# Kernel optimization log

Measured on AMD Instinct MI355X. Metric: run time of the kernel, lower is better.

Reference implementation:

```python
"""Hybrid decoder trunk: DEPTH layers of a Griffin-style gated parallel mixer block
(LongNet dilated sliding-window attention + HGRN2 gated linear recurrence), wrapped
in a Conformer-style macaron pair of half-step SwiGLU FFNs, with a per-layer
cross-attention sub-layer into a fixed memory, and a final RMSNorm.

Inputs:
  x          (BATCH, SEQ, D_MODEL) float32   residual stream
  mem        (BATCH, N_MEM, D_MODEL) float32 memory tokens
  positions  (BATCH, SEQ) int32              token positions for rotary
  weights    stacked over layers with a leading DEPTH axis
Output:
  (BATCH, SEQ, D_MODEL) float32
"""
import jax, jax.numpy as jnp
from jax import lax

D_MODEL = 1024
BATCH = 4
SEQ = 4096
DEPTH = 2

N_MEM = 256
ATT_GROUPS = ((128, 1), (512, 4), (2048, 16))
N_ATT_GROUPS = len(ATT_GROUPS)
ATT_HEADS = 4
ATT_HEAD_DIM = 128
ATT_WIDTH = ATT_HEADS * ATT_HEAD_DIM
Q_BLOCK = 128
HGRN_EXPAND = 128
HGRN_WIDTH = D_MODEL
HGRN_HEADS = HGRN_WIDTH // HGRN_EXPAND
HGRN_CHUNK = 64
D_FF = 2816
X_HEADS = 4
X_HEAD_DIM = D_MODEL // X_HEADS
ROPE_THETA = 10000.0
EPS = 1e-6
IN_SIZES = (N_ATT_GROUPS * ATT_WIDTH,) * 3 + (HGRN_WIDTH,) * 4 + (D_MODEL,) * 2
N_IN = sum(IN_SIZES)


def rms_norm(x, g):
    xf = x.astype(jnp.float32)
    y = xf * lax.rsqrt(jnp.mean(xf * xf, axis=-1, keepdims=True) + EPS)
    return (y * g.astype(jnp.float32)).astype(x.dtype)


def swiglu(h, w_gu, w_down):
    gate, up = jnp.split(h @ w_gu, 2, axis=-1)
    return (jax.nn.silu(gate) * up) @ w_down


def rope_tables(positions, dim, dtype):
    inv_freq = ROPE_THETA ** (-jnp.arange(0, dim, 2, dtype=jnp.float32) / dim)
    ang = positions.astype(jnp.float32)[..., None] * inv_freq
    cos = jnp.cos(ang)[:, :, None, None, :].astype(dtype)
    sin = jnp.sin(ang)[:, :, None, None, :].astype(dtype)
    return cos, sin


def apply_rope(x, cos, sin):
    x1, x2 = jnp.split(x, 2, axis=-1)
    return jnp.concatenate([x1 * cos - x2 * sin, x2 * cos + x1 * sin], axis=-1)


def dilated_attention(q, k, v):
    """Causal LongNet-style mixture of dilations.
    q,k,v: (B,T,G,H,dh). Group g query at t attends keys t - j*d_g, j=0..window_g/d_g
    (gathered by stride). Head slot h of all groups is merged by weighting each group's
    output with its softmax denominator (i.e. a joint softmax over the union of keys).
    Returns (B,T,H*dh)."""
    B, T, G, H, dh = q.shape
    n_blk = T // Q_BLOCK
    scale = dh ** -0.5
    k_groups = [k[:, :, gi] for gi in range(G)]
    v_groups = [v[:, :, gi] for gi in range(G)]

    def block(b):
        t0 = b * Q_BLOCK
        tq = t0 + jnp.arange(Q_BLOCK)
        q_blk = lax.dynamic_slice_in_dim(q, t0, Q_BLOCK, axis=1)
        outs, lses = [], []
        for gi, (window, dil) in enumerate(ATT_GROUPS):
            j = jnp.arange(window // dil + 1)
            idx = tq[:, None] - dil * j[None, :]
            valid = idx >= 0
            idx = jnp.maximum(idx, 0)
            k_sel = k_groups[gi][:, idx]
            v_sel = v_groups[gi][:, idx]
            s = jnp.einsum('bqhd,bqjhd->bqhj', q_blk[:, :, gi], k_sel,
                           preferred_element_type=jnp.float32) * scale
            s = jnp.where(valid[None, :, None, :], s, -jnp.inf)
            m = jnp.max(s, axis=-1, keepdims=True)
            p = jnp.exp(s - m)
            den = jnp.sum(p, axis=-1)
            o = jnp.einsum('bqhj,bqjhd->bqhd', p, v_sel.astype(jnp.float32)) / den[..., None]
            outs.append(o)
            lses.append(m[..., 0] + jnp.log(den))
        w = jax.nn.softmax(jnp.stack(lses, axis=-1), axis=-1)
        o = jnp.einsum('bqhgd,bqhg->bqhd', jnp.stack(outs, axis=-2), w)
        return o.astype(q.dtype)

    o = lax.map(block, jnp.arange(n_blk))
    return o.transpose(1, 0, 2, 3, 4).reshape(B, T, H * dh)


def hgrn2_recurrence(q, f_logit, i, lb):
    """HGRN2 chunkwise: f = lb + (1-lb)*sigmoid(f_logit), S_t = diag(f_t) S_{t-1} + (1-f_t) i_t^T,
    o_t = S_t^T q_t. q,f_logit,i: (B,T,H,N); lb: (H*N,). Returns (B,T,H,N) float32."""
    B, T, H, N = q.shape
    C = HGRN_CHUNK
    NC = T // C
    lb = lb.reshape(H, N).astype(jnp.float32)
    f = lb + (1.0 - lb) * jax.nn.sigmoid(f_logit.astype(jnp.float32))
    g = jnp.log(f)
    k = 1.0 - f
    qs = q.astype(jnp.float32) * (N ** -0.5)

    def to_chunks(a):
        return a.reshape(B, NC, C, H, a.shape[-1]).transpose(1, 0, 3, 2, 4)

    causal = jnp.tril(jnp.ones((C, C), dtype=bool))

    def step(S, inp):
        qc, kc, vc, gc = inp
        b = jnp.cumsum(gc, axis=2)
        diff = b[:, :, :, None, :] - b[:, :, None, :, :]
        decay = jnp.exp(jnp.where(causal[:, :, None], diff, -jnp.inf))
        A = jnp.einsum('bhtn,bhsn,bhtsn->bhts', qc, kc, decay)
        o = (jnp.einsum('bhts,bhsv->bhtv', A, vc)
             + jnp.einsum('bhtn,bhnv->bhtv', qc * jnp.exp(b), S))
        b_last = b[:, :, -1:, :]
        S = (jnp.exp(b_last[:, :, 0, :])[..., None] * S
             + jnp.einsum('bhsn,bhsv->bhnv', kc * jnp.exp(b_last - b), vc))
        return S, o

    S0 = jnp.zeros((B, H, N, i.shape[-1]), jnp.float32)
    _, o = lax.scan(step, S0, (to_chunks(qs), to_chunks(k),
                               to_chunks(i.astype(jnp.float32)), to_chunks(g)))
    return o.transpose(1, 0, 3, 2, 4).reshape(B, T, H, -1)


def cross_attention(h, mem_n, wq, wkv, wo):
    B, T, _ = h.shape
    M = mem_n.shape[1]
    q = (h @ wq).reshape(B, T, X_HEADS, X_HEAD_DIM)
    k, v = jnp.split(mem_n @ wkv, 2, axis=-1)
    k = k.reshape(B, M, X_HEADS, X_HEAD_DIM)
    v = v.reshape(B, M, X_HEADS, X_HEAD_DIM)
    s = jnp.einsum('bthd,bmhd->bhtm', q, k, preferred_element_type=jnp.float32) * (X_HEAD_DIM ** -0.5)
    p = jax.nn.softmax(s, axis=-1)
    o = jnp.einsum('bhtm,bmhd->bthd', p, v.astype(jnp.float32)).astype(h.dtype)
    return o.reshape(B, T, X_HEADS * X_HEAD_DIM) @ wo


def setup_inputs(seed: int = 0) -> dict:
    key = jax.random.key(seed)
    ks = iter(jax.random.split(key, 32))
    f32 = jnp.float32

    def w(shape, fan_in):
        return jax.random.normal(next(ks), shape, f32) * (fan_in ** -0.5)

    def gain(shape):
        return 1.0 + 0.02 * jax.random.normal(next(ks), shape, f32)

    L = DEPTH
    return {
        "x": jax.random.normal(next(ks), (BATCH, SEQ, D_MODEL), f32),
        "mem": jax.random.normal(next(ks), (BATCH, N_MEM, D_MODEL), f32),
        "positions": jnp.broadcast_to(jnp.arange(SEQ, dtype=jnp.int32), (BATCH, SEQ)),
        "ffn1_norm": gain((L, D_MODEL)),
        "ffn1_w_gu": w((L, D_MODEL, 2 * D_FF), D_MODEL),
        "ffn1_w_down": w((L, D_FF, D_MODEL), D_FF),
        "mix_norm": gain((L, D_MODEL)),
        "w_in": w((L, D_MODEL, N_IN), D_MODEL),
        "hgrn_lower_bounds": 0.1 * jax.random.normal(next(ks), (L, HGRN_WIDTH), f32),
        "hgrn_head_norm": gain((L, HGRN_WIDTH)),
        "w_att_branch": w((L, ATT_WIDTH, D_MODEL), ATT_WIDTH),
        "w_hgrn_branch": w((L, HGRN_WIDTH, D_MODEL), HGRN_WIDTH),
        "w_mix_out": w((L, D_MODEL, D_MODEL), D_MODEL),
        "xattn_norm": gain((L, D_MODEL)),
        "mem_norm": gain((L, D_MODEL)),
        "xattn_wq": w((L, D_MODEL, X_HEADS * X_HEAD_DIM), D_MODEL),
        "xattn_wkv": w((L, D_MODEL, 2 * X_HEADS * X_HEAD_DIM), D_MODEL),
        "xattn_wo": w((L, X_HEADS * X_HEAD_DIM, D_MODEL), X_HEADS * X_HEAD_DIM),
        "ffn2_norm": gain((L, D_MODEL)),
        "ffn2_w_gu": w((L, D_MODEL, 2 * D_FF), D_MODEL),
        "ffn2_w_down": w((L, D_FF, D_MODEL), D_FF),
        "final_norm": gain((D_MODEL,)),
    }


def reference(x, mem, positions, ffn1_norm, ffn1_w_gu, ffn1_w_down, mix_norm, w_in,
              hgrn_lower_bounds, hgrn_head_norm, w_att_branch, w_hgrn_branch, w_mix_out,
              xattn_norm, mem_norm, xattn_wq, xattn_wkv, xattn_wo,
              ffn2_norm, ffn2_w_gu, ffn2_w_down, final_norm):
    B, T, _ = x.shape
    cos, sin = rope_tables(positions, ATT_HEAD_DIM, x.dtype)
    lb_p = jax.nn.softmax(hgrn_lower_bounds.astype(jnp.float32), axis=0)
    lb_all = jnp.cumsum(lb_p, axis=0) - lb_p[0]
    split_at = [sum(IN_SIZES[:n]) for n in range(1, len(IN_SIZES))]

    for l in range(DEPTH):
        x = x + 0.5 * swiglu(rms_norm(x, ffn1_norm[l]), ffn1_w_gu[l], ffn1_w_down[l])

        h = rms_norm(x, mix_norm[l])
        z = h @ w_in[l]
        q_a, k_a, v_a, q_b, f_b, i_b, og_b, gate_a, gate_b = jnp.split(z, split_at, axis=-1)
        att_shape = (B, T, N_ATT_GROUPS, ATT_HEADS, ATT_HEAD_DIM)
        q_a = apply_rope(q_a.reshape(att_shape), cos, sin)
        k_a = apply_rope(k_a.reshape(att_shape), cos, sin)
        v_a = v_a.reshape(att_shape)
        y_a = dilated_attention(q_a, k_a, v_a) @ w_att_branch[l]

        hg_shape = (B, T, HGRN_HEADS, HGRN_EXPAND)
        o_b = hgrn2_recurrence(q_b.reshape(hg_shape), f_b.reshape(hg_shape),
                               i_b.reshape(hg_shape), lb_all[l])
        o_b = rms_norm(o_b, hgrn_head_norm[l].reshape(HGRN_HEADS, HGRN_EXPAND))
        o_b = o_b.reshape(B, T, HGRN_WIDTH).astype(x.dtype) * jax.nn.silu(og_b)
        y_b = o_b @ w_hgrn_branch[l]

        merged = jax.nn.sigmoid(gate_a) * y_a + jax.nn.sigmoid(gate_b) * y_b
        x = x + merged @ w_mix_out[l]

        x = x + cross_attention(rms_norm(x, xattn_norm[l]), rms_norm(mem, mem_norm[l]),
                                xattn_wq[l], xattn_wkv[l], xattn_wo[l])

        x = x + 0.5 * swiglu(rms_norm(x, ffn2_norm[l]), ffn2_w_gu[l], ffn2_w_down[l])

    return rms_norm(x, final_norm)
```

## Files before the change

kernel.hip:

```cpp
#include <hip/hip_runtime.h>
#include <hip/hip_cooperative_groups.h>
#include <cstdio>
#include <cstdint>
namespace cg = cooperative_groups;
namespace pg8 {
#define PG8_LAS __attribute__((address_space(3)))
typedef unsigned short bf16_t;
typedef short bf16x8 __attribute__((ext_vector_type(8)));
typedef float f32x4 __attribute__((ext_vector_type(4)));
typedef unsigned u32x4 __attribute__((ext_vector_type(4)));
constexpr int BM = 256, BK = 64, HALF = 128, HTB = HALF * BK * 2  , STAGE_BYTES = 8 * HTB, NXCD = 8, WGM = 8;

__host__ __device__ __forceinline__ int lds_byte(int r, int c) { const int st = (r >> 4) * 2 + (c >> 5), rr = r & 15, cc = c & 31, ob = rr * 64 + cc * 2; return st * 1024 + (ob ^ (((ob >> 9) & 1) << 5)); }
__host__ __device__ __forceinline__ void stage_rc(int b, int& R, int& C) { const int st = b / 1024, sb = b % 1024, swz = sb ^ (((sb >> 9) & 1) << 5); R = (st >> 1) * 16 + swz / 64; C = (st & 1) * 32 + (swz % 64) / 2; }
__host__ __device__ __forceinline__ int perm32(int rho) { const int n = rho >> 4, i = rho & 15; return 8 * (i >> 2) + 4 * n + (i & 3); }

struct Unit { int pm, pn; };
struct Gemm { const bf16_t* A; const bf16_t* Bt; int M, N, K, lda, ldb; };

struct StaticOrder {
    int nM, nN, nwg, G, c;
    __host__ __device__ void init(int M, int N, int G_, int c_) { nM = M / BM; nN = N / BM; nwg = nM * nN; G = G_; c = c_; }
    __host__ __device__ bool next(int i, Unit& u) const {
        const long L = (long)i * G + c; if (L >= nwg) return false;
// ... 258 lines not shown
                    float r[8];
#pragma unroll
                    for (int q = 0; q < 4; ++q) {
                        const float a0 = acc[ai][bj][m][q >> 1][(q & 1) * 2], a1 = acc[ai][bj][m][q >> 1][(q & 1) * 2 + 1];
                        r[2 * q] = sigmoidf_(lo16(gv[q])) * a0 + (ADD ? lo16(pv[q]) : 0.f);
                        r[2 * q + 1] = sigmoidf_(hi16(gv[q])) * a1 + (ADD ? hi16(pv[q]) : 0.f);
                    }
                    u32x4 w; w.x = pk2(r[0], r[1]); w.y = pk2(r[2], r[3]); w.z = pk2(r[4], r[5]); w.w = pk2(r[6], r[7]);
                    *(u32x4*)mp = w;
                }
            }
    }
};

template <class Epi>
DI void run_gemm(LAS unsigned char* lds, const bf16* A, int lda, const bf16* Bt, int ldb, int Mr, int N, int K, int G, int c, const Epi& E) {
    pg8::Gemm g{A, Bt, Mr, N, K, lda, ldb}; pg8::StaticOrder S; S.init(Mr, N, G, c);
    pg8::gemm_phase<Epi, pg8::StaticOrder, true, true>(lds, g, S, E);
}

DI void conv_item(const float* W, int K, int Nsrc, int srcoff, int Nout, bool GU, const float* gain, bf16* WT, LAS float* scr, int item, int lane) {
    const int nblk = Nout / 32, kb = item / nblk, nb = item % nblk, k0 = 64 * kb, n0 = 32 * nb;
    const int src0 = srcoff + (GU ? (((n0 & 255) >> 7) * DFF + 128 * (n0 >> 8) + (n0 & 127)) : n0);
#pragma unroll 8
    for (int i = 0; i < 32; ++i) { const int kk = 2 * i + (lane >> 5); const float g = gain ? gain[k0 + kk] : 1.0f;
        scr[kk * 33 + (lane & 31)] = W[(size_t)(k0 + kk) * Nsrc + src0 + (lane & 31)] * g; }
    asm volatile("s_waitcnt lgkmcnt(0)" ::: "memory");
    const int c = lane & 7;
#pragma unroll
    for (int j = 0; j < 4; ++j) { const int n = (lane >> 3) + 8 * j; const LAS float* s = scr + (8 * c) * 33 + n;
        u32x4 o; o.x = pk2(s[0 * 33], s[1 * 33]); o.y = pk2(s[2 * 33], s[3 * 33]); o.z = pk2(s[4 * 33], s[5 * 33]); o.w = pk2(s[6 * 33], s[7 * 33]);
        *(u32x4*)(WT + (size_t)(n0 + n) * K + k0 + 8 * c) = o; }
    asm volatile("s_waitcnt lgkmcnt(0)" ::: "memory");
}

struct Args { const void* in[22]; float* out; unsigned char* ws; };

template <int SET> DI void conv_weights(const Args& a, LAS unsigned char* L, int gw, int NGW, int wave, int lane) {
    LAS float* scr = (LAS float*)(L + wave * 16384);
    unsigned char* ws = a.ws;
    int it = gw;
#define CONV(l_, idx, K_, Ns_, so_, No_, GU_, gidx, dst_) { const float* Wp = (const float*)a.in[idx] + (size_t)(l_) * (K_) * (Ns_); const float* gp = (gidx) >= 0 ? (const float*)a.in[(gidx) >= 0 ? (gidx) : 0] + (size_t)(l_) * (K_) : nullptr; \
        const int nitems = ((K_) / 64) * ((No_) / 32); for (; it < nitems; it += NGW) conv_item(Wp, K_, Ns_, so_, No_, GU_, gp, (bf16*)(ws + (dst_)), scr, it, lane); it -= nitems; }
    if (SET == 0) {
        CONV(0, 4, D, 2 * DFF, 0, 2 * DFF, true, 3, W_GU1)
        CONV(0, 5, DFF, D, 0, D, false, -1, W_DN1)
        CONV(0, 7, D, 10752, 0, 10752, false, 6, W_IN)
        CONV(0, 10, 512, D, 0, D, false, -1, W_AB)
        CONV(0, 11, D, D, 0, D, false, -1, W_HB)
// ... 127 lines not shown
        bf16x8 pf[5];
#pragma unroll
        for (int pp = 0; pp < 5; ++pp) { u32x4 pw; pw.x = pk2(s[2 * pp][0], s[2 * pp][1]); pw.y = pk2(s[2 * pp][2], s[2 * pp][3]); pw.z = pk2(s[2 * pp + 1][0], s[2 * pp + 1][1]); pw.w = pk2(s[2 * pp + 1][2], s[2 * pp + 1][3]); pf[pp] = mk8(pw); }
        f32x4 o[8];
#pragma unroll
        for (int dt = 0; dt < 8; ++dt) { o[dt] = (f32x4){0.f, 0.f, 0.f, 0.f};
            const int dh = 16 * dt + fr, sw = (2 * dt + (fr >> 3)) & 7;
            const LAS unsigned char* va = VL + dh * VSTR + 32 * tw + ((fq ^ sw) << 3); const LAS unsigned char* vb2 = VL + dh * VSTR + 32 * tw + (((fq + 4) ^ sw) << 3);
#pragma unroll
            for (int pp = 0; pp < 5; ++pp) { const s16x4 lo = *(const LAS s16x4*)(va + 64 * pp), hi = *(const LAS s16x4*)(vb2 + 64 * pp);
                const bf16x8 vb = __builtin_shufflevector(lo, hi, 0, 1, 2, 3, 4, 5, 6, 7); o[dt] = MFMA16(pf[pp], vb, o[dt]); }
        }
        const float inv = 1.0f / den, lse = mx + __logf(den);
#pragma unroll
        for (int e = 0; e < 4; ++e) { const float iq = __shfl(inv, 4 * fq + e);
            bf16* op = OG + (size_t)(tokbase + ((u0 + 16 * wid + 4 * fq + e) << dsh)) * 1536 + colq + fr;
#pragma unroll
            for (int dt = 0; dt < 8; ++dt) op[16 * dt] = (bf16)f2bf(o[dt][e] * iq); }
        if (lane < 16) LSE[tq * 12 + g * 4 + h] = lse;
    }
}

DI void merge_phase(const bf16* OG, const float* LSE, bf16* AO, int gtid, int NGT) {
    for (int idx = gtid; idx < M * 64; idx += NGT) {
        const int tok = idx >> 6, h = (idx >> 4) & 3, c = idx & 15;
        const float l0 = LSE[(size_t)tok * 12 + h], l1 = LSE[(size_t)tok * 12 + 4 + h], l2 = LSE[(size_t)tok * 12 + 8 + h];
        const float mx = fmaxf(l0, fmaxf(l1, l2)); float w0 = __expf(l0 - mx), w1 = __expf(l1 - mx), w2 = __expf(l2 - mx); const float inv = 1.0f / (w0 + w1 + w2); w0 *= inv; w1 *= inv; w2 *= inv;
        const bf16* p = OG + (size_t)tok * 1536 + h * 128 + 8 * c;
        const u32x4 a = *(const u32x4*)p, b = *(const u32x4*)(p + 512), d = *(const u32x4*)(p + 1024); u32x4 o;
#pragma unroll
        for (int q = 0; q < 4; ++q) o[q] = pk2(w0 * lo16(a[q]) + w1 * lo16(b[q]) + w2 * lo16(d[q]), w0 * hi16(a[q]) + w1 * hi16(b[q]) + w2 * hi16(d[q]));
        *(u32x4*)(AO + (size_t)tok * 512 + h * 128 + 8 * c) = o;
    }
}

DI void xattn_stage_vt(LAS unsigned char* VL, const bf16* memVT, int b, int h, int hh, int tid) {
#pragma unroll
    for (int i = 0; i < 8; ++i) { const int p = tid + 512 * i, dhr = p >> 5, c = p & 31;
        const u32x4 x = *(const u32x4*)(memVT + (size_t)(h * 256 + 128 * hh + dhr) * MROWS + b * NMEM + 8 * c);
        u32x2 lo, hi; lo.x = x.x; lo.y = x.y; hi.x = x.z; hi.y = x.w;
        *(LAS u32x2*)(VL + vt_off(dhr, 2 * c)) = lo; *(LAS u32x2*)(VL + vt_off(dhr, 2 * c + 1)) = hi; }
}
DI void xattn_phase(LAS unsigned char* L, const bf16* Qx, const bf16* memK, const bf16* memVT, bf16* Ox, int G, int bid, int tid) {
    const int wid = __builtin_amdgcn_readfirstlane(tid >> 6), lane = tid & 63, fr = lane & 15, fq = lane >> 4;
    LAS unsigned char* KL = L; LAS unsigned char* VL = L + KL_BYTES;
    for (int unit = bid; unit < 512; unit += G) {
        const int j = unit & 31, h = (unit >> 5) & 3, b = unit >> 7;
        const int tok0 = b * T + 128 * j; const size_t tq = (size_t)(tok0 + 16 * wid + fr);
        bf16x8 qf[8];
#pragma unroll
        for (int k = 0; k < 8; ++k) qf[k] = *(const bf16x8*)(Qx + tq * D + h * 256 + 32 * k + 8 * fq);
        f32x4 s[16];
#pragma unroll
        for (int kt = 0; kt < 16; ++kt) s[kt] = (f32x4){0.f, 0.f, 0.f, 0.f};
#pragma unroll
// ... 32 lines not shown
            if (hh == 1) { __syncthreads(); xattn_stage_vt(VL, memVT, b, h, 1, tid); __syncthreads(); }
            f32x4 o[8];
#pragma unroll
            for (int dt = 0; dt < 8; ++dt) { o[dt] = (f32x4){0.f, 0.f, 0.f, 0.f};
                const int dh = 16 * dt + fr, sw = (2 * dt + (fr >> 3)) & 7;
                const LAS unsigned char* va = VL + dh * VSTR + ((fq ^ sw) << 3); const LAS unsigned char* vb2 = VL + dh * VSTR + (((fq + 4) ^ sw) << 3);
#pragma unroll
                for (int pp = 0; pp < 8; ++pp) { const s16x4 lo = *(const LAS s16x4*)(va + 64 * pp), hi = *(const LAS s16x4*)(vb2 + 64 * pp);
                    const bf16x8 vb = __builtin_shufflevector(lo, hi, 0, 1, 2, 3, 4, 5, 6, 7); o[dt] = MFMA16(pf[pp], vb, o[dt]); }
            }
#pragma unroll
            for (int e = 0; e < 4; ++e) { bf16* op = Ox + (size_t)(tok0 + 16 * wid + 4 * fq + e) * D + h * 256 + 128 * hh + fr;
#pragma unroll
                for (int dt = 0; dt < 8; ++dt) op[16 * dt] = (bf16)f2bf(o[dt][e] * iq[e]); }
        }
    }
}

constexpr int H1_QA = 0, H1_KA = 64 * 272, H1_VT = 2 * 64 * 272, H1_TOT = H1_VT + 128 * 144;
template <bool DRY> DI void hgrn1_phase(LAS unsigned char* L, bf16* Z2, const float* lbraw, int layer, float* DEC, unsigned long long* OI, int G, int bid, int tid) {
    const int wid = __builtin_amdgcn_readfirstlane(tid >> 6), lane = tid & 63, fr = lane & 15, fq = lane >> 4;
    const int n = tid & 127, rg = tid >> 7, tt = wid & 3, vh = wid >> 2;
    LAS float* TOT = (LAS float*)(L + H1_TOT);
    for (int unit = bid; unit < 2048; unit += G) {
        const int c = unit & 63, h = (unit >> 6) & 7, b = unit >> 9, tok0 = b * T + 64 * c, ch = h * 128 + n;
        float lbv = 0.f;
        if (layer > 0) { const float e0 = lbraw[ch], e1 = lbraw[D + ch]; lbv = 1.0f / (1.0f + expf(e0 - e1)); }
        float q[16], cs[16], kg[16]; unsigned short vr[16];
        bf16* base = Z2 + (size_t)(tok0 + 16 * rg) * NH2 + ch;
#pragma unroll
        for (int r = 0; r < 16; ++r) { const bf16* p = base + (size_t)r * NH2; q[r] = bf2f(p[0]); cs[r] = bf2f(p[1024]); vr[r] = p[2048]; }
        float run = 0.f;
#pragma unroll
        for (int r = 0; r < 16; ++r) { const float fl = cs[r]; const float sg = __builtin_amdgcn_rcpf(1.0f + __expf(-fl)); const float f = lbv + (1.0f - lbv) * sg;
            kg[r] = (1.0f - lbv) * (1.0f - sg); run += __logf(f); cs[r] = run; }
        asm volatile("s_waitcnt vmcnt(0)" ::: "memory");
        TOT[rg * 128 + n] = run;
        __syncthreads();
        const float t0 = TOT[n], t1 = TOT[128 + n], t2 = TOT[256 + n], t3 = TOT[384 + n];
        const float off = rg == 0 ? 0.f : (rg == 1 ? t0 : (rg == 2 ? t0 + t1 : t0 + t1 + t2));
        const float bmid = t0 + t1, blast = (t0 + t1) + (t2 + t3);
        const float qscale = 0.08838834764831845f;
        float kh[16];
#pragma unroll
        for (int r = 0; r < 16; ++r) { const float bt = off + cs[r]; const float qs = q[r] * qscale; const int row = 16 * rg + r;
            if (!DRY) base[(size_t)r * NH2] = (bf16)f2bf(qs * __expf(bt));
            *(LAS unsigned short*)(L + H1_QA + row * 272 + n * 2) = (unsigned short)f2bf(qs * __expf(bt - bmid));
            *(LAS unsigned short*)(L + H1_KA + row * 272 + n * 2) = (unsigned short)f2bf(kg[r] * __expf(bmid - bt));
            kh[r] = kg[r] * __expf(blast - bt); }
        u32x4 k0, k1, v0, v1;
#pragma unroll
        for (int qd = 0; qd < 4; ++qd) { k0[qd] = pk2(kh[2 * qd], kh[2 * qd + 1]); k1[qd] = pk2(kh[8 + 2 * qd], kh[9 + 2 * qd]);
            v0[qd] = (unsigned)vr[2 * qd] | ((unsigned)vr[2 * qd + 1] << 16); v1[qd] = (unsigned)vr[8 + 2 * qd] | ((unsigned)vr[9 + 2 * qd] << 16); }
        bf16* slot = Z2 + (size_t)(tok0 + (n >> 1)) * NH2 + h * 128 + (n & 1) * 64 + 16 * rg;
        if (!DRY) { *(u32x4*)(slot + 1024) = k0; *(u32x4*)(slot + 1024 + 8) = k1;
        *(u32x4*)(slot + 2048) = v0; *(u32x4*)(slot + 2048 + 8) = v1; }
        *(LAS u32x4*)(L + H1_VT + n * 144 + 32 * rg) = v0; *(LAS u32x4*)(L + H1_VT + n * 144 + 32 * rg + 16) = v1;
        if (!DRY && rg == 0) DEC[(size_t)unit * 128 + n] = __expf(blast);
        __syncthreads();
// ... 1 lines not shown
#pragma unroll
        for (int k4 = 0; k4 < 4; ++k4) bq[k4] = *(const LAS bf16x8*)(L + H1_QA + (16 * tt + fr) * 272 + (32 * k4 + 8 * fq) * 2);
        f32x4 at[4];
#pragma unroll
        for (int st = 0; st < 4; ++st) { at[st] = (f32x4){0.f, 0.f, 0.f, 0.f};
            if (st <= tt) {
#pragma unroll
                for (int k4 = 0; k4 < 4; ++k4) { const bf16x8 av = *(const LAS bf16x8*)(L + H1_KA + (16 * st + fr) * 272 + (32 * k4 + 8 * fq) * 2); at[st] = MFMA16(av, bq[k4], at[st]); }
                if (st == tt) {
#pragma unroll
                    for (int e = 0; e < 4; ++e) if (4 * fq + e > fr) at[st][e] = 0.f; }
            } }
        bf16x8 pf[2];
#pragma unroll
        for (int pp = 0; pp < 2; ++pp) { u32x4 pw; pw.x = pk2(at[2 * pp][0], at[2 * pp][1]); pw.y = pk2(at[2 * pp][2], at[2 * pp][3]); pw.z = pk2(at[2 * pp + 1][0], at[2 * pp + 1][1]); pw.w = pk2(at[2 * pp + 1][2], at[2 * pp + 1][3]); pf[pp] = mk8(pw); }
#pragma unroll
        for (int vi = 0; vi < 4; ++vi) { const int vt = 4 * vh + vi; f32x4 o = (f32x4){0.f, 0.f, 0.f, 0.f};
#pragma unroll
            for (int pp = 0; pp < 2; ++pp) { const LAS unsigned char* vp = L + H1_VT + (16 * vt + fr) * 144 + (32 * pp + 4 * fq) * 2;
                const s16x4 lo = *(const LAS s16x4*)vp, hi = *(const LAS s16x4*)(vp + 32);
                const bf16x8 vb = __builtin_shufflevector(lo, hi, 0, 1, 2, 3, 4, 5, 6, 7); o = MFMA16(vb, pf[pp], o); }
            if (!DRY) OI[((size_t)(unit * 4 + tt) * 8 + vt) * 64 + lane] = (unsigned long long)pk2(o[0], o[1]) | ((unsigned long long)pk2(o[2], o[3]) << 32);
            }
    }
}

constexpr int H2_BUF = 36352, H2_KHT = 17408, H2_DEC = 35840;
template <bool DRY> DI void hgrn2_phase(LAS unsigned char* L, bf16* Z2, const float* DEC, const unsigned long long* OI, int bh2, int tid) {
    const int wv = __builtin_amdgcn_readfirstlane(tid >> 6), lane = tid & 63, fr = lane & 15, fq = lane >> 4;
    const int bh = bh2 >> 1, w = 4 * (bh2 & 1) + (wv & 3); const bool cw = wv < 4;
    const int b = bh >> 3, h = bh & 7, unit0 = bh * 64, vcol = 16 * w + fr;
    u32x4 sq[2], sk[2]; f32x4 sd = (f32x4){0.f, 0.f, 0.f, 0.f};
#define H2_LOAD(cc) do { const int tok0_ = b * T + 64 * (cc); _Pragma("unroll") for (int i = 0; i < 2; ++i) { const int p = tid + 512 * i, row = p >> 4, cb = p & 15; \
        const bf16* rp = Z2 + (size_t)(tok0_ + row) * NH2 + h * 128 + 8 * cb; sq[i] = *(const u32x4*)rp; sk[i] = *(const u32x4*)(rp + 1024); } \
        if (tid < 32) sd = *(const f32x4*)(DEC + (size_t)(unit0 + (cc)) * 128 + 4 * tid); } while (0)
#define H2_WRITE(bi) do { LAS unsigned char* B_ = L + (bi) * H2_BUF; _Pragma("unroll") for (int i = 0; i < 2; ++i) { const int p = tid + 512 * i, row = p >> 4, cb = p & 15; \
        *(LAS u32x4*)(B_ + row * 272 + 16 * cb) = sq[i]; *(LAS u32x4*)(B_ + H2_KHT + (2 * row + (cb >> 3)) * 144 + 16 * (cb & 7)) = sk[i]; } \
        if (tid < 32) *(LAS f32x4*)(B_ + H2_DEC + 16 * tid) = sd; } while (0)
#define H2_PRIV(cc, VT_, OI_) do { const int tok0_ = b * T + 64 * (cc); \
        const bf16* vp_ = Z2 + (size_t)(tok0_ + (vcol >> 1)) * NH2 + 2048 + h * 128 + (vcol & 1) * 64 + 8 * fq; VT_[0] = *(const u32x4*)vp_; VT_[1] = *(const u32x4*)(vp_ + 32); \
        _Pragma("unroll") for (int tt_ = 0; tt_ < 4; ++tt_) OI_[tt_] = OI[((size_t)((unit0 + (cc)) * 4 + tt_) * 8 + w) * 64 + lane]; } while (0)
    u32x4 vtf[2]; unsigned long long oi[4];
    H2_LOAD(0); H2_WRITE(0); H2_PRIV(0, vtf, oi);
    f32x4 S[8];
#pragma unroll
    for (int nt = 0; nt < 8; ++nt) S[nt] = (f32x4){0.f, 0.f, 0.f, 0.f};
    __syncthreads();
    for (int c = 0; c < 64; ++c) {
        LAS unsigned char* Bc = L + (c & 1) * H2_BUF;
        asm volatile("" : "+v"(vtf[0]), "+v"(vtf[1]), "+v"(oi[0]), "+v"(oi[1]), "+v"(oi[2]), "+v"(oi[3]));
        u32x4 nvt[2]; unsigned long long noi[4];
        const int cn = c + 1 < 64 ? c + 1 : c;
        H2_LOAD(cn); H2_PRIV(cn, nvt, noi);
        if (cw) {
        bf16x8 qa[4][4];
#pragma unroll
        for (int tt = 0; tt < 4; ++tt)
#pragma unroll
            for (int np = 0; np < 4; ++np) { const LAS unsigned char* qp = Bc + (16 * tt + fr) * 272 + (32 * np + 4 * fq) * 2;
                const s16x4 lo = *(const LAS s16x4*)qp, hi = *(const LAS s16x4*)(qp + 32); qa[tt][np] = __builtin_shufflevector(lo, hi, 0, 1, 2, 3, 4, 5, 6, 7); }
        bf16x8 sb[4];
#pragma unroll
        for (int np = 0; np < 4; ++np) { u32x4 pw; pw.x = pk2(S[2 * np][0], S[2 * np][1]); pw.y = pk2(S[2 * np][2], S[2 * np][3]); pw.z = pk2(S[2 * np + 1][0], S[2 * np + 1][1]); pw.w = pk2(S[2 * np + 1][2], S[2 * np + 1][3]); sb[np] = mk8(pw); }
        f32x4 o[4];
#pragma unroll
        for (int tt = 0; tt < 4; ++tt) { const unsigned lo = (unsigned)oi[tt], hi = (unsigned)(oi[tt] >> 32); o[tt] = (f32x4){lo16(lo), hi16(lo), lo16(hi), hi16(hi)}; }
#pragma unroll
        for (int np = 0; np < 4; ++np)
#pragma unroll
            for (int tt = 0; tt < 4; ++tt) o[tt] = MFMA16(sb[np], qa[tt][np], o[tt]);
        const int tok0 = b * T + 64 * c;
        if (!DRY) {
#pragma unroll
            for (int tt = 0; tt < 4; ++tt) *(unsigned long long*)(Z2 + (size_t)(tok0 + 16 * tt + fr) * NH2 + h * 128 + 16 * w + 4 * fq) = (unsigned long long)pk2(o[tt][0], o[tt][1]) | ((unsigned long long)pk2(o[tt][2], o[tt][3]) << 32);
        } else { asm volatile("" :: "v"(o[0]), "v"(o[1]), "v"(o[2]), "v"(o[3])); }
        bf16x8 ka[8][2];
#pragma unroll
        for (int nt = 0; nt < 8; ++nt)
#pragma unroll
            for (int ks = 0; ks < 2; ++ks) ka[nt][ks] = *(const LAS bf16x8*)(Bc + H2_KHT + (16 * nt + fr) * 144 + (32 * ks + 8 * fq) * 2);
#pragma unroll
        for (int nt = 0; nt < 8; ++nt) { const f32x4 dv = *(const LAS f32x4*)(Bc + H2_DEC + (16 * nt + 4 * fq) * 4); S[nt] = S[nt] * dv; }
#pragma unroll
        for (int ks = 0; ks < 2; ++ks)
#pragma unroll
            for (int nt = 0; nt < 8; ++nt) S[nt] = MFMA16(ka[nt][ks], mk8(vtf[ks]), S[nt]);
        }
        if (c + 1 < 64) H2_WRITE((c + 1) & 1);
        vtf[0] = nvt[0]; vtf[1] = nvt[1];
#pragma unroll
        for (int i = 0; i < 4; ++i) oi[i] = noi[i];
        LBAR();
    }
#undef H2_LOAD
#undef H2_WRITE
#undef H2_PRIV
}
DI void hgrn3_phase(bf16* Z2, const float* gain, int gtid, int NGT) {
    for (int idx = gtid; idx < M * 8 * 16; idx += NGT) {
        const int j = idx & 15, item = idx >> 4, h = item & 7, tok = item >> 3;
        const bf16* op = Z2 + (size_t)tok * NH2 + h * 128 + 8 * j; bf16* gp = Z2 + (size_t)tok * NH2 + 3072 + h * 128 + 8 * j;
        const u32x4 ov = *(const u32x4*)op, gv = *(const u32x4*)gp;
        const f32x4 g0 = *(const f32x4*)(gain + h * 128 + 8 * j), g1 = *(const f32x4*)(gain + h * 128 + 8 * j + 4);
        float of[8], gf[8]; float ss = 0.f;
#pragma unroll
        for (int q = 0; q < 4; ++q) { of[2 * q] = lo16(ov[q]); of[2 * q + 1] = hi16(ov[q]); gf[2 * q] = lo16(gv[q]); gf[2 * q + 1] = hi16(gv[q]); ss += of[2 * q] * of[2 * q] + of[2 * q + 1] * of[2 * q + 1]; }
        ss = row16_sum(ss);
        const float rstd = __builtin_amdgcn_rsqf(ss * (1.0f / 128.0f) + EPS);
        float r[8];
#pragma unroll
        for (int q = 0; q < 8; ++q) { const float gn = q < 4 ? g0[q & 3] : g1[q & 3]; r[q] = of[q] * rstd * gn * (gf[q] * __builtin_amdgcn_rcpf(1.0f + __expf(-gf[q]))); }
        u32x4 w; w.x = pk2(r[0], r[1]); w.y = pk2(r[2], r[3]); w.z = pk2(r[4], r[5]); w.w = pk2(r[6], r[7]);
        *(u32x4*)gp = w;
    }
}

#define XB_TMO      128
#define XB_XCNT(j)  (256  + 64 * (j))
#define XB_XSUB(j)  (1280 + 64 * (j))
#define XB_XGEN(j)  (2304 + 64 * (j))
#define XB_TOP      3328
#define XB_TOPGEN   3392
#define XCD_BAR_WORDS 3456
#define XB_SPIN_CAP (1u << 18)

__device__ __forceinline__ unsigned xb_ld(unsigned* p)              { return __hip_atomic_load(p, __ATOMIC_RELAXED, __HIP_MEMORY_SCOPE_AGENT); }
__device__ __forceinline__ unsigned xb_add(unsigned* p, unsigned v) { return __hip_atomic_fetch_add(p, v, __ATOMIC_RELAXED, __HIP_MEMORY_SCOPE_AGENT); }
__device__ __forceinline__ unsigned xb_xcc_id() { return (unsigned)__builtin_amdgcn_s_getreg((3 << 11) | 20) & 0xFu; }
#define XB_SPIN(cond, bar) do { unsigned _sp = 0; while (cond) { __builtin_amdgcn_s_sleep(1); \
    if ((++_sp & 255u) == 0u) { if (xb_ld(&(bar)[XB_TMO])) break; if (_sp > XB_SPIN_CAP) { atomicAdd(&(bar)[XB_TMO], 1u); break; } } } } while (0)

struct XcdBarrier {
    unsigned* bar; unsigned x;
    volatile LAS unsigned* st;
};

// ... 37 lines not shown
            xb_add(&bar[XB_XGEN(b.x)], 1u);
            asm volatile("s_waitcnt vmcnt(0)" ::: "memory");
        } else {
            XB_SPIN(xb_ld(&bar[XB_XGEN(b.x)]) == gen, bar);
            __builtin_amdgcn_fence(__ATOMIC_ACQUIRE, "agent");
            asm volatile("s_waitcnt vmcnt(0)" ::: "memory");
        }
    }
    __syncthreads();
}

#ifndef PROBE_SYNC
#define PROBE_SYNC 0
#endif
#ifndef PROBE_ATT
#define PROBE_ATT 0
#endif
#ifndef PROBE_GEMM
#define PROBE_GEMM 0
#endif
#ifndef PROBE_HG
#define PROBE_HG 0
#endif
#ifndef PROBE_CONV
#define PROBE_CONV 0
#endif
#define GSYNC() do { xcd_barrier(xbar); if (PROBE_SYNC) xcd_barrier(xbar); } while (0)
#define REP(n) for (int rep_ = 0; rep_ < 1 + (n); ++rep_)
#define FRESH() size_t zoff_ = 0; asm volatile("" : "+s"(zoff_)); unsigned char* ws = a.ws + zoff_; int tid = threadIdx.x; asm volatile("" : "+v"(tid)); \
    const int lane = tid & 63, wave = __builtin_amdgcn_readfirstlane(tid >> 6); int G = gridDim.x, bid = blockIdx.x; asm volatile("" : "+s"(G), "+s"(bid)); \
    const int gw = bid * 8 + wave, NGW = G * 8, gtid = bid * 512 + tid, NGT = G * 512; float* X = (float*)((unsigned char*)a.out + zoff_); \
    bf16* Xb = (bf16*)(ws + WS_XB); float* ssq = (float*)(ws + WS_SSQ); bf16* Z = (bf16*)(ws + WS_Z); \
    (void)lane; (void)gw; (void)NGW; (void)gtid; (void)NGT; (void)Xb; (void)ssq; (void)Z; (void)X;

__global__ void __launch_bounds__(512, 2) fwd_megakernel(Args a) {
    extern __shared__ __attribute__((aligned(16))) unsigned char lds_raw[];
    LAS unsigned char* L = (LAS unsigned char*)lds_raw;
    volatile LAS unsigned* MISC = (volatile LAS unsigned*)(L + LDS_BYTES - 64);
    if (threadIdx.x < 16) MISC[threadIdx.x] = 0u;
    __syncthreads();
    const XcdBarrier xbar = xcd_barrier_post((unsigned*)(a.ws + WS_CTL), MISC);

    REP(PROBE_CONV) { FRESH(); conv_weights<0>(a, L, gw, NGW, wave, lane); }
    { FRESH(); prologue_misc(a, gw, NGW, lane, gtid, NGT); }
    cg::this_grid().sync();

    for (int l = 0; l < 2; ++l) {
        REP(PROBE_GEMM) { FRESH(); run_gemm(L, Xb, D, (const bf16*)(ws + W_GU1), D, M, 2 * DFF, D, G, bid, EpiSwiglu{Z, ssq}); }
        GSYNC();
        { FRESH(); run_gemm(L, Z, DFF, (const bf16*)(ws + W_DN1), DFF, M, D, DFF, G, bid, EpiResid{l == 0 ? (const float*)a.in[0] : X, X, Xb, ssq, 0.5f}); }
        GSYNC();
        REP(PROBE_GEMM) { FRESH(); run_gemm(L, Xb, D, (const bf16*)(ws + W_IN), D, M, NATT, D, G, bid, EpiZ{Z, NATT, ssq}); }
        GSYNC();
        REP(PROBE_ATT) { FRESH(); dil_attn_phase(L, Z, (const float*)(ws + WS_COS), (const float*)(ws + WS_SIN), (bf16*)(ws + WS_OG), (float*)(ws + WS_LSE), G, bid, tid); }
        GSYNC();
        REP(PROBE_GEMM) { FRESH(); run_gemm(L, Xb, D, (const bf16*)(ws + W_IN) + (size_t)NATT * D, D, M, NH2, D, G, bid, EpiZ{Z, NH2, ssq}); }
        { FRESH(); merge_phase((const bf16*)(ws + WS_OG), (const float*)(ws + WS_LSE), (bf16*)(ws + WS_AO), gtid, NGT); }
        GSYNC();
#if PROBE_HG & 1
        { FRESH(); hgrn1_phase<true>(L, Z, (const float*)a.in[8], l, (float*)(ws + WS_DEC), (unsigned long long*)(ws + WS_OG), G, bid, tid); }
#endif
        { FRESH(); hgrn1_phase<false>(L, Z, (const float*)a.in[8], l, (float*)(ws + WS_DEC), (unsigned long long*)(ws + WS_OG), G, bid, tid); }
        GSYNC();
        { FRESH();
#if PROBE_HG & 2
          if (bid < 64) { hgrn2_phase<true>(L, Z, (const float*)(ws + WS_DEC), (const unsigned long long*)(ws + WS_OG), bid, tid); __syncthreads(); }
#endif
          if (bid < 64) hgrn2_phase<false>(L, Z, (const float*)(ws + WS_DEC), (const unsigned long long*)(ws + WS_OG), bid, tid);
          else if (l == 0) {
            const int G2 = G - 64, c2 = bid - 64;
#pragma unroll
            for (int ll = 0; ll < 2; ++ll) {
                const bf16* memN = (const bf16*)(ws + WS_MEMN) + (size_t)ll * MROWS * D; const bf16* Wkv = (const bf16*)(ws + (ll ? WS_WKV1 : W_KV));
                run_gemm(L, memN, D, Wkv, D, MROWS, D, D, G2, (c2 + 32 * ll) % G2, EpiZ{(bf16*)(ws + (ll ? WS_MEMK1 : WS_MEMK)), D, nullptr});
                run_gemm(L, Wkv + (size_t)D * D, D, memN, D, D, MROWS, D, G2, (c2 + 32 * ll + 16) % G2, EpiZ{(bf16*)(ws + (ll ? WS_MEMVT1 : WS_MEMVT)), MROWS, nullptr});
            }
            conv_weights<1>(a, L, c2 * 8 + wave, G2 * 8, wave, lane);
          } else conv_weights<2>(a, L, (bid - 64) * 8 + wave, (G - 64) * 8, wave, lane);
        }
        GSYNC();
        { FRESH(); hgrn3_phase(Z, (const float*)a.in[9] + (size_t)l * D, gtid, NGT); }
        GSYNC();
        REP(PROBE_GEMM) { FRESH(); run_gemm(L, Xb, D, (const bf16*)(ws + W_IN) + (size_t)(NATT + NH2) * D, D, M, 2048, D, G, bid, EpiZ{Z, NH2, ssq}); }
        GSYNC();
        { FRESH(); run_gemm(L, (const bf16*)(ws + WS_AO), 512, (const bf16*)(ws + W_AB), 512, M, D, 512, G, bid, EpiGate<false>{Z, NH2, Z + 2048, NH2}); }
        { FRESH(); run_gemm(L, Z + 3072, NH2, (const bf16*)(ws + W_HB), D, M, D, D, G, bid, EpiGate<true>{Z + 1024, NH2, Z + 2048, NH2}); }
        GSYNC();
        { FRESH(); run_gemm(L, Z + 2048, NH2, (const bf16*)(ws + W_MO), D, M, D, D, G, bid, EpiResid{X, X, Xb, ssq, 1.0f}); }
        GSYNC();
        REP(PROBE_GEMM) { FRESH(); run_gemm(L, Xb, D, (const bf16*)(ws + W_Q), D, M, D, D, G, bid, EpiZ{Z, D, ssq}); }
        GSYNC();
        REP(PROBE_ATT) { FRESH(); xattn_phase(L, Z, (const bf16*)(ws + (l ? WS_MEMK1 : WS_MEMK)), (const bf16*)(ws + (l ? WS_MEMVT1 : WS_MEMVT)), Z + (size_t)M * D, G, bid, tid); }
        GSYNC();
        { FRESH(); run_gemm(L, Z + (size_t)M * D, D, (const bf16*)(ws + W_O), D, M, D, D, G, bid, EpiResid{X, X, Xb, ssq, 1.0f}); }
        GSYNC();
        REP(PROBE_GEMM) { FRESH(); run_gemm(L, Xb, D, (const bf16*)(ws + W_GU2), D, M, 2 * DFF, D, G, bid, EpiSwiglu{Z, ssq}); }
        GSYNC();
        { FRESH(); run_gemm(L, Z, DFF, (const bf16*)(ws + W_DN2), DFF, M, D, DFF, G, bid, EpiResid{X, X, Xb, ssq, 0.5f}); }
        GSYNC();
    }
    { FRESH();
      const float* fg = (const float*)a.in[21];
      for (int m = gw; m < M; m += NGW) {
        f32x4* xr = (f32x4*)(X + (size_t)m * D) + lane; const f32x4* gr = (const f32x4*)fg + lane;
        f32x4 v[4]; float s = 0.f;
#pragma unroll
        for (int j = 0; j < 4; ++j) { v[j] = xr[64 * j]; s += (v[j][0] * v[j][0] + v[j][1] * v[j][1]) + (v[j][2] * v[j][2] + v[j][3] * v[j][3]); }
        const float rs = 1.0f / sqrtf(wave_sum(s) * (1.0f / D) + EPS);
#pragma unroll
        for (int j = 0; j < 4; ++j) xr[64 * j] = v[j] * rs * gr[64 * j];
      } }
}

extern "C" void kernel_launch(void* const* d_in, const int* in_sizes, int n_in, void* d_out, int out_size, void* d_ws, size_t ws_size, hipStream_t stream) {
    static int grid = 0;
    if (grid == 0) {
        if (n_in != 22 || out_size != M * D || ws_size < WS_END) { fprintf(stderr, "kernel_launch: unexpected shapes (n_in %d out %d ws %zu)\n", n_in, out_size, ws_size); grid = -1; return; }
        int dev = 0, cus = 0, per_cu = 0;
        hipGetDevice(&dev); hipDeviceGetAttribute(&cus, hipDeviceAttributeMultiprocessorCount, dev);
        hipFuncSetAttribute((const void*)fwd_megakernel, hipFuncAttributeMaxDynamicSharedMemorySize, LDS_BYTES);
// ... 15 lines not shown
```

Measured before the change: 3.501 ms.

## Prefetch HGRN inputs, keep HGRN2 output in fragment layout, batch merge loads

HGRN1 now prefetches the next unit's q/f/v rows into registers while the current unit computes. HGRN2 writes its outputs to a workspace buffer in MFMA fragment order instead of scattering them into Z, and HGRN3 is rewritten per wave to read that layout and apply the head RMSNorm and silu gate. The merge phase and the weight conversion issue all their loads up front so the memory requests overlap. Disabled probe paths are also added. The costs are higher register pressure and a reliance on the OG workspace being large enough for the fragment layout.

```diff
diff --git a/kernel.hip b/kernel.hip
--- a/kernel.hip
+++ b/kernel.hip
@@ -304,9 +304,11 @@
 DI void conv_item(const float* W, int K, int Nsrc, int srcoff, int Nout, bool GU, const float* gain, bf16* WT, LAS float* scr, int item, int lane) {
     const int nblk = Nout / 32, kb = item / nblk, nb = item % nblk, k0 = 64 * kb, n0 = 32 * nb;
     const int src0 = srcoff + (GU ? (((n0 & 255) >> 7) * DFF + 128 * (n0 >> 8) + (n0 & 127)) : n0);
-#pragma unroll 8
-    for (int i = 0; i < 32; ++i) { const int kk = 2 * i + (lane >> 5); const float g = gain ? gain[k0 + kk] : 1.0f;
-        scr[kk * 33 + (lane & 31)] = W[(size_t)(k0 + kk) * Nsrc + src0 + (lane & 31)] * g; }
+    float wv[32];
+#pragma unroll
+    for (int i = 0; i < 32; ++i) { const int kk = 2 * i + (lane >> 5); wv[i] = W[(size_t)(k0 + kk) * Nsrc + src0 + (lane & 31)]; }
+#pragma unroll
+    for (int i = 0; i < 32; ++i) { const int kk = 2 * i + (lane >> 5); const float g = gain ? gain[k0 + kk] : 1.0f; scr[kk * 33 + (lane & 31)] = wv[i] * g; }
     asm volatile("s_waitcnt lgkmcnt(0)" ::: "memory");
     const int c = lane & 7;
 #pragma unroll
@@ -480,15 +482,21 @@
 }
 
 DI void merge_phase(const bf16* OG, const float* LSE, bf16* AO, int gtid, int NGT) {
-    for (int idx = gtid; idx < M * 64; idx += NGT) {
-        const int tok = idx >> 6, h = (idx >> 4) & 3, c = idx & 15;
-        const float l0 = LSE[(size_t)tok * 12 + h], l1 = LSE[(size_t)tok * 12 + 4 + h], l2 = LSE[(size_t)tok * 12 + 8 + h];
-        const float mx = fmaxf(l0, fmaxf(l1, l2)); float w0 = __expf(l0 - mx), w1 = __expf(l1 - mx), w2 = __expf(l2 - mx); const float inv = 1.0f / (w0 + w1 + w2); w0 *= inv; w1 *= inv; w2 *= inv;
-        const bf16* p = OG + (size_t)tok * 1536 + h * 128 + 8 * c;
-        const u32x4 a = *(const u32x4*)p, b = *(const u32x4*)(p + 512), d = *(const u32x4*)(p + 1024); u32x4 o;
-#pragma unroll
-        for (int q = 0; q < 4; ++q) o[q] = pk2(w0 * lo16(a[q]) + w1 * lo16(b[q]) + w2 * lo16(d[q]), w0 * hi16(a[q]) + w1 * hi16(b[q]) + w2 * hi16(d[q]));
-        *(u32x4*)(AO + (size_t)tok * 512 + h * 128 + 8 * c) = o;
+    for (int idx0 = gtid; idx0 < M * 64; idx0 += 4 * NGT) {
+        u32x4 xa[4], xb[4], xd[4]; float l0[4], l1[4], l2[4]; bf16* op[4];
+#pragma unroll
+        for (int u = 0; u < 4; ++u) { const int idx = idx0 + u * NGT; const bool ok = idx < M * 64; const int tok = ok ? idx >> 6 : 0, h = (idx >> 4) & 3, c = idx & 15;
+            l0[u] = LSE[(size_t)tok * 12 + h]; l1[u] = LSE[(size_t)tok * 12 + 4 + h]; l2[u] = LSE[(size_t)tok * 12 + 8 + h];
+            const bf16* p = OG + (size_t)tok * 1536 + h * 128 + 8 * c; xa[u] = *(const u32x4*)p; xb[u] = *(const u32x4*)(p + 512); xd[u] = *(const u32x4*)(p + 1024);
+            op[u] = ok ? AO + (size_t)tok * 512 + h * 128 + 8 * c : nullptr; }
+#pragma unroll
+        for (int u = 0; u < 4; ++u) {
+            const float mx = fmaxf(l0[u], fmaxf(l1[u], l2[u])); float w0 = __expf(l0[u] - mx), w1 = __expf(l1[u] - mx), w2 = __expf(l2[u] - mx); const float inv = __builtin_amdgcn_rcpf(w0 + w1 + w2); w0 *= inv; w1 *= inv; w2 *= inv;
+            u32x4 o;
+#pragma unroll
+            for (int q = 0; q < 4; ++q) o[q] = pk2(w0 * lo16(xa[u][q]) + w1 * lo16(xb[u][q]) + w2 * lo16(xd[u][q]), w0 * hi16(xa[u][q]) + w1 * hi16(xb[u][q]) + w2 * hi16(xd[u][q]));
+            if (op[u]) *(u32x4*)op[u] = o;
+        }
     }
 }
 
@@ -567,19 +575,27 @@
     const int wid = __builtin_amdgcn_readfirstlane(tid >> 6), lane = tid & 63, fr = lane & 15, fq = lane >> 4;
     const int n = tid & 127, rg = tid >> 7, tt = wid & 3, vh = wid >> 2;
     LAS float* TOT = (LAS float*)(L + H1_TOT);
+    unsigned short rq[16], rf[16], rv[16];
+#define H1_RAW(uu, RQ, RF, RV) do { const int c_ = (uu) & 63, h_ = ((uu) >> 6) & 7, b_ = (uu) >> 9; const bf16* p_ = Z2 + (size_t)(b_ * T + 64 * c_ + 16 * rg) * NH2 + h_ * 128 + n; \
+        _Pragma("unroll") for (int r = 0; r < 16; ++r) { RQ[r] = p_[(size_t)r * NH2]; RF[r] = p_[(size_t)r * NH2 + 1024]; RV[r] = p_[(size_t)r * NH2 + 2048]; } } while (0)
+    if (bid < 2048) H1_RAW(bid, rq, rf, rv);
     for (int unit = bid; unit < 2048; unit += G) {
         const int c = unit & 63, h = (unit >> 6) & 7, b = unit >> 9, tok0 = b * T + 64 * c, ch = h * 128 + n;
         float lbv = 0.f;
         if (layer > 0) { const float e0 = lbraw[ch], e1 = lbraw[D + ch]; lbv = 1.0f / (1.0f + expf(e0 - e1)); }
+        asm volatile("" : "+v"(rq[0]), "+v"(rq[1]), "+v"(rq[2]), "+v"(rq[3]), "+v"(rq[4]), "+v"(rq[5]), "+v"(rq[6]), "+v"(rq[7]), "+v"(rq[8]), "+v"(rq[9]), "+v"(rq[10]), "+v"(rq[11]), "+v"(rq[12]), "+v"(rq[13]), "+v"(rq[14]), "+v"(rq[15]));
+        asm volatile("" : "+v"(rf[0]), "+v"(rf[1]), "+v"(rf[2]), "+v"(rf[3]), "+v"(rf[4]), "+v"(rf[5]), "+v"(rf[6]), "+v"(rf[7]), "+v"(rf[8]), "+v"(rf[9]), "+v"(rf[10]), "+v"(rf[11]), "+v"(rf[12]), "+v"(rf[13]), "+v"(rf[14]), "+v"(rf[15]));
+        asm volatile("" : "+v"(rv[0]), "+v"(rv[1]), "+v"(rv[2]), "+v"(rv[3]), "+v"(rv[4]), "+v"(rv[5]), "+v"(rv[6]), "+v"(rv[7]), "+v"(rv[8]), "+v"(rv[9]), "+v"(rv[10]), "+v"(rv[11]), "+v"(rv[12]), "+v"(rv[13]), "+v"(rv[14]), "+v"(rv[15]));
         float q[16], cs[16], kg[16]; unsigned short vr[16];
         bf16* base = Z2 + (size_t)(tok0 + 16 * rg) * NH2 + ch;
 #pragma unroll
-        for (int r = 0; r < 16; ++r) { const bf16* p = base + (size_t)r * NH2; q[r] = bf2f(p[0]); cs[r] = bf2f(p[1024]); vr[r] = p[2048]; }
+        for (int r = 0; r < 16; ++r) { q[r] = bf2f(rq[r]); cs[r] = bf2f(rf[r]); vr[r] = rv[r]; }
+        unsigned short nq[16], nf[16], nv[16];
+        { const int nu = unit + G < 2048 ? unit + G : unit; H1_RAW(nu, nq, nf, nv); }
         float run = 0.f;
 #pragma unroll
         for (int r = 0; r < 16; ++r) { const float fl = cs[r]; const float sg = __builtin_amdgcn_rcpf(1.0f + __expf(-fl)); const float f = lbv + (1.0f - lbv) * sg;
             kg[r] = (1.0f - lbv) * (1.0f - sg); run += __logf(f); cs[r] = run; }
-        asm volatile("s_waitcnt vmcnt(0)" ::: "memory");
         TOT[rg * 128 + n] = run;
         __syncthreads();
         const float t0 = TOT[n], t1 = TOT[128 + n], t2 = TOT[256 + n], t3 = TOT[384 + n];
@@ -627,11 +643,15 @@
                 const bf16x8 vb = __builtin_shufflevector(lo, hi, 0, 1, 2, 3, 4, 5, 6, 7); o = MFMA16(vb, pf[pp], o); }
             if (!DRY) OI[((size_t)(unit * 4 + tt) * 8 + vt) * 64 + lane] = (unsigned long long)pk2(o[0], o[1]) | ((unsigned long long)pk2(o[2], o[3]) << 32);
             }
-    }
+#pragma unroll
+        for (int r = 0; r < 16; ++r) { rq[r] = nq[r]; rf[r] = nf[r]; rv[r] = nv[r]; }
+    }
+#undef H1_RAW
 }
 
 constexpr int H2_BUF = 36352, H2_KHT = 17408, H2_DEC = 35840;
-template <bool DRY> DI void hgrn2_phase(LAS unsigned char* L, bf16* Z2, const float* DEC, const unsigned long long* OI, int bh2, int tid) {
+template <bool DRY> DI void hgrn2_phase(LAS unsigned char* L, bf16* Z2, const float* DEC, unsigned long long* OIW, int bh2, int tid) {
+    const unsigned long long* OI = OIW;
     const int wv = __builtin_amdgcn_readfirstlane(tid >> 6), lane = tid & 63, fr = lane & 15, fq = lane >> 4;
     const int bh = bh2 >> 1, w = 4 * (bh2 & 1) + (wv & 3); const bool cw = wv < 4;
     const int b = bh >> 3, h = bh & 7, unit0 = bh * 64, vcol = 16 * w + fr;
@@ -674,10 +694,9 @@
         for (int np = 0; np < 4; ++np)
 #pragma unroll
             for (int tt = 0; tt < 4; ++tt) o[tt] = MFMA16(sb[np], qa[tt][np], o[tt]);
-        const int tok0 = b * T + 64 * c;
         if (!DRY) {
 #pragma unroll
-            for (int tt = 0; tt < 4; ++tt) *(unsigned long long*)(Z2 + (size_t)(tok0 + 16 * tt + fr) * NH2 + h * 128 + 16 * w + 4 * fq) = (unsigned long long)pk2(o[tt][0], o[tt][1]) | ((unsigned long long)pk2(o[tt][2], o[tt][3]) << 32);
+            for (int tt = 0; tt < 4; ++tt) OIW[((size_t)((unit0 + c) * 4 + tt) * 8 + w) * 64 + lane] = (unsigned long long)pk2(o[tt][0], o[tt][1]) | ((unsigned long long)pk2(o[tt][2], o[tt][3]) << 32);
         } else { asm volatile("" :: "v"(o[0]), "v"(o[1]), "v"(o[2]), "v"(o[3])); }
         bf16x8 ka[8][2];
 #pragma unroll
@@ -701,22 +720,26 @@
 #undef H2_WRITE
 #undef H2_PRIV
 }
-DI void hgrn3_phase(bf16* Z2, const float* gain, int gtid, int NGT) {
-    for (int idx = gtid; idx < M * 8 * 16; idx += NGT) {
-        const int j = idx & 15, item = idx >> 4, h = item & 7, tok = item >> 3;
-        const bf16* op = Z2 + (size_t)tok * NH2 + h * 128 + 8 * j; bf16* gp = Z2 + (size_t)tok * NH2 + 3072 + h * 128 + 8 * j;
-        const u32x4 ov = *(const u32x4*)op, gv = *(const u32x4*)gp;
-        const f32x4 g0 = *(const f32x4*)(gain + h * 128 + 8 * j), g1 = *(const f32x4*)(gain + h * 128 + 8 * j + 4);
-        float of[8], gf[8]; float ss = 0.f;
-#pragma unroll
-        for (int q = 0; q < 4; ++q) { of[2 * q] = lo16(ov[q]); of[2 * q + 1] = hi16(ov[q]); gf[2 * q] = lo16(gv[q]); gf[2 * q + 1] = hi16(gv[q]); ss += of[2 * q] * of[2 * q] + of[2 * q + 1] * of[2 * q + 1]; }
-        ss = row16_sum(ss);
+DI void hgrn3_phase(bf16* Z2, const unsigned long long* OI, const float* gain, int gw, int NGW, int lane) {
+    const int fr = lane & 15, fq = lane >> 4;
+    for (int it = gw; it < 2048 * 4; it += NGW) {
+        const int unit = it >> 2, tt = it & 3, c = unit & 63, h = (unit >> 6) & 7, b = unit >> 9;
+        bf16* gp = Z2 + (size_t)(b * T + 64 * c + 16 * tt + fr) * NH2 + 3072 + h * 128 + 4 * fq;
+        unsigned long long ov[8], gv[8];
+#pragma unroll
+        for (int vt = 0; vt < 8; ++vt) { ov[vt] = OI[((size_t)(unit * 4 + tt) * 8 + vt) * 64 + lane]; gv[vt] = *(const unsigned long long*)(gp + 16 * vt); }
+        float ss = 0.f;
+#pragma unroll
+        for (int vt = 0; vt < 8; ++vt) { const unsigned lo = (unsigned)ov[vt], hi = (unsigned)(ov[vt] >> 32); ss += (lo16(lo) * lo16(lo) + hi16(lo) * hi16(lo)) + (lo16(hi) * lo16(hi) + hi16(hi) * hi16(hi)); }
+        ss += __shfl_xor(ss, 16); ss += __shfl_xor(ss, 32);
         const float rstd = __builtin_amdgcn_rsqf(ss * (1.0f / 128.0f) + EPS);
-        float r[8];
-#pragma unroll
-        for (int q = 0; q < 8; ++q) { const float gn = q < 4 ? g0[q & 3] : g1[q & 3]; r[q] = of[q] * rstd * gn * (gf[q] * __builtin_amdgcn_rcpf(1.0f + __expf(-gf[q]))); }
-        u32x4 w; w.x = pk2(r[0], r[1]); w.y = pk2(r[2], r[3]); w.z = pk2(r[4], r[5]); w.w = pk2(r[6], r[7]);
-        *(u32x4*)gp = w;
+#pragma unroll
+        for (int vt = 0; vt < 8; ++vt) { const f32x4 g4 = *(const f32x4*)(gain + h * 128 + 16 * vt + 4 * fq);
+            const unsigned lo = (unsigned)ov[vt], hi = (unsigned)(ov[vt] >> 32), glo = (unsigned)gv[vt], ghi = (unsigned)(gv[vt] >> 32);
+            const float of[4] = {lo16(lo), hi16(lo), lo16(hi), hi16(hi)}, gf[4] = {lo16(glo), hi16(glo), lo16(ghi), hi16(ghi)}; float r[4];
+#pragma unroll
+            for (int e = 0; e < 4; ++e) r[e] = of[e] * rstd * g4[e] * (gf[e] * __builtin_amdgcn_rcpf(1.0f + __expf(-gf[e])));
+            *(unsigned long long*)(gp + 16 * vt) = (unsigned long long)pk2(r[0], r[1]) | ((unsigned long long)pk2(r[2], r[3]) << 32); }
     }
 }
 
@@ -800,6 +823,9 @@
 #ifndef PROBE_HG
 #define PROBE_HG 0
 #endif
+#ifndef PROBE_RES
+#define PROBE_RES 0
+#endif
 #ifndef PROBE_CONV
 #define PROBE_CONV 0
 #endif
@@ -826,11 +852,15 @@
     for (int l = 0; l < 2; ++l) {
         REP(PROBE_GEMM) { FRESH(); run_gemm(L, Xb, D, (const bf16*)(ws + W_GU1), D, M, 2 * DFF, D, G, bid, EpiSwiglu{Z, ssq}); }
         GSYNC();
+#if PROBE_RES
+        { FRESH(); run_gemm(L, Z, DFF, (const bf16*)(ws + W_DN1), DFF, M, D, DFF, G, bid, EpiResid{l == 0 ? (const float*)a.in[0] : X, X, Xb, ssq, l == 0 ? 0.5f : 0.0f}); }
+        GSYNC();
+#endif
         { FRESH(); run_gemm(L, Z, DFF, (const bf16*)(ws + W_DN1), DFF, M, D, DFF, G, bid, EpiResid{l == 0 ? (const float*)a.in[0] : X, X, Xb, ssq, 0.5f}); }
         GSYNC();
         REP(PROBE_GEMM) { FRESH(); run_gemm(L, Xb, D, (const bf16*)(ws + W_IN), D, M, NATT, D, G, bid, EpiZ{Z, NATT, ssq}); }
         GSYNC();
-        REP(PROBE_ATT) { FRESH(); dil_attn_phase(L, Z, (const float*)(ws + WS_COS), (const float*)(ws + WS_SIN), (bf16*)(ws + WS_OG), (float*)(ws + WS_LSE), G, bid, tid); }
+        REP(PROBE_ATT & 1) { FRESH(); dil_attn_phase(L, Z, (const float*)(ws + WS_COS), (const float*)(ws + WS_SIN), (bf16*)(ws + WS_OG), (float*)(ws + WS_LSE), G, bid, tid); }
         GSYNC();
         REP(PROBE_GEMM) { FRESH(); run_gemm(L, Xb, D, (const bf16*)(ws + W_IN) + (size_t)NATT * D, D, M, NH2, D, G, bid, EpiZ{Z, NH2, ssq}); }
         { FRESH(); merge_phase((const bf16*)(ws + WS_OG), (const float*)(ws + WS_LSE), (bf16*)(ws + WS_AO), gtid, NGT); }
@@ -842,9 +872,9 @@
         GSYNC();
         { FRESH();
 #if PROBE_HG & 2
-          if (bid < 64) { hgrn2_phase<true>(L, Z, (const float*)(ws + WS_DEC), (const unsigned long long*)(ws + WS_OG), bid, tid); __syncthreads(); }
-#endif
-          if (bid < 64) hgrn2_phase<false>(L, Z, (const float*)(ws + WS_DEC), (const unsigned long long*)(ws + WS_OG), bid, tid);
+          if (bid < 64) { hgrn2_phase<true>(L, Z, (const float*)(ws + WS_DEC), (unsigned long long*)(ws + WS_OG), bid, tid); __syncthreads(); }
+#endif
+          if (bid < 64) hgrn2_phase<false>(L, Z, (const float*)(ws + WS_DEC), (unsigned long long*)(ws + WS_OG), bid, tid);
           else if (l == 0) {
             const int G2 = G - 64, c2 = bid - 64;
 #pragma unroll
@@ -857,23 +887,35 @@
           } else conv_weights<2>(a, L, (bid - 64) * 8 + wave, (G - 64) * 8, wave, lane);
         }
         GSYNC();
-        { FRESH(); hgrn3_phase(Z, (const float*)a.in[9] + (size_t)l * D, gtid, NGT); }
+        { FRESH(); hgrn3_phase(Z, (const unsigned long long*)(ws + WS_OG), (const float*)a.in[9] + (size_t)l * D, gw, NGW, lane); }
         GSYNC();
         REP(PROBE_GEMM) { FRESH(); run_gemm(L, Xb, D, (const bf16*)(ws + W_IN) + (size_t)(NATT + NH2) * D, D, M, 2048, D, G, bid, EpiZ{Z, NH2, ssq}); }
         GSYNC();
         { FRESH(); run_gemm(L, (const bf16*)(ws + WS_AO), 512, (const bf16*)(ws + W_AB), 512, M, D, 512, G, bid, EpiGate<false>{Z, NH2, Z + 2048, NH2}); }
         { FRESH(); run_gemm(L, Z + 3072, NH2, (const bf16*)(ws + W_HB), D, M, D, D, G, bid, EpiGate<true>{Z + 1024, NH2, Z + 2048, NH2}); }
         GSYNC();
+#if PROBE_RES
+        { FRESH(); run_gemm(L, Z + 2048, NH2, (const bf16*)(ws + W_MO), D, M, D, D, G, bid, EpiResid{X, X, Xb, ssq, 0.0f}); }
+        GSYNC();
+#endif
         { FRESH(); run_gemm(L, Z + 2048, NH2, (const bf16*)(ws + W_MO), D, M, D, D, G, bid, EpiResid{X, X, Xb, ssq, 1.0f}); }
         GSYNC();
         REP(PROBE_GEMM) { FRESH(); run_gemm(L, Xb, D, (const bf16*)(ws + W_Q), D, M, D, D, G, bid, EpiZ{Z, D, ssq}); }
         GSYNC();
-        REP(PROBE_ATT) { FRESH(); xattn_phase(L, Z, (const bf16*)(ws + (l ? WS_MEMK1 : WS_MEMK)), (const bf16*)(ws + (l ? WS_MEMVT1 : WS_MEMVT)), Z + (size_t)M * D, G, bid, tid); }
-        GSYNC();
+        REP((PROBE_ATT >> 1) & 1) { FRESH(); xattn_phase(L, Z, (const bf16*)(ws + (l ? WS_MEMK1 : WS_MEMK)), (const bf16*)(ws + (l ? WS_MEMVT1 : WS_MEMVT)), Z + (size_t)M * D, G, bid, tid); }
+        GSYNC();
+#if PROBE_RES
+        { FRESH(); run_gemm(L, Z + (size_t)M * D, D, (const bf16*)(ws + W_O), D, M, D, D, G, bid, EpiResid{X, X, Xb, ssq, 0.0f}); }
+        GSYNC();
+#endif
         { FRESH(); run_gemm(L, Z + (size_t)M * D, D, (const bf16*)(ws + W_O), D, M, D, D, G, bid, EpiResid{X, X, Xb, ssq, 1.0f}); }
         GSYNC();
         REP(PROBE_GEMM) { FRESH(); run_gemm(L, Xb, D, (const bf16*)(ws + W_GU2), D, M, 2 * DFF, D, G, bid, EpiSwiglu{Z, ssq}); }
         GSYNC();
+#if PROBE_RES
+        { FRESH(); run_gemm(L, Z, DFF, (const bf16*)(ws + W_DN2), DFF, M, D, DFF, G, bid, EpiResid{X, X, Xb, ssq, 0.0f}); }
+        GSYNC();
+#endif
         { FRESH(); run_gemm(L, Z, DFF, (const bf16*)(ws + W_DN2), DFF, M, D, DFF, G, bid, EpiResid{X, X, Xb, ssq, 0.5f}); }
         GSYNC();
     }
```

New measurement: 3.347 ms. -4.4%, faster.
